# Performance work log

Measured on AMD Instinct MI355X. Metric: run time of the kernel, lower is better.

Reference implementation:

```python
"""Hybrid conditioned decoder block: parallel S5 state-space branch and stick-breaking attention branch merged by per-channel sigmoid gates, followed by a SwiGLU FFN. Every sub-layer is modulated adaLN-style by a per-sequence conditioning vector.

Inputs:  x (BATCH, SEQ, D_MODEL) float32, c (BATCH, D_MODEL) float32, plus learned parameters (stacked with a leading DEPTH axis).
Output:  (BATCH, SEQ, D_MODEL) float32.
"""
import math
import jax, jax.numpy as jnp
from jax import lax
import numpy as np

D_MODEL = 1024
BATCH = 4
SEQ = 4096
DEPTH = 1

S5_WIDTH = D_MODEL // 2
S5_GROUP = 16
S5_GROUPS = S5_WIDTH // S5_GROUP
S5_STATE = 64
ATTN_HEADS = 8
HEAD_DIM = 64
ATTN_WIDTH = ATTN_HEADS * HEAD_DIM
Q_BLOCK = 128
FFN_HIDDEN = int(math.ceil(8 * D_MODEL / 3 / 256)) * 256
N_ADA = 6
RMS_EPS = 1e-6
IN_SIZES = (S5_WIDTH, ATTN_WIDTH, ATTN_WIDTH, ATTN_WIDTH, D_MODEL, D_MODEL)
IN_SPLITS = tuple(int(s) for s in np.cumsum(IN_SIZES)[:-1])
IN_WIDTH = int(sum(IN_SIZES))


def rmsnorm(x, g):
    xf = x.astype(jnp.float32)
    xf = xf * lax.rsqrt(jnp.mean(xf * xf, axis=-1, keepdims=True) + RMS_EPS)
    return (xf * g.astype(jnp.float32)).astype(x.dtype)


def modulate(h, shift, scale):
    return h * (1.0 + scale) + shift


def _linear_recurrence(e1, e2):
    a1, b1 = e1
    a2, b2 = e2
    return a2 * a1, a2 * b1 + b2


def s5_branch(u, lam_re, lam_im, log_dt, b_re, b_im, c_re, c_im, d_skip, w_glu, b_glu):
    """u: (B, T, S5_WIDTH) -> (B, T, S5_WIDTH). Grouped MIMO complex-diagonal SSM with ZOH, then GLU."""
    bsz, seq, _ = u.shape
    uf = u.astype(jnp.float32).reshape(bsz, seq, S5_GROUPS, S5_GROUP)
    lam = lax.complex(lam_re.astype(jnp.float32), lam_im.astype(jnp.float32))
    dt = jnp.exp(log_dt.astype(jnp.float32))[:, None]
    lam_bar = jnp.exp(lam * dt)
    b = lax.complex(b_re.astype(jnp.float32), b_im.astype(jnp.float32))
    b_bar = ((lam_bar - 1.0) / lam)[..., None] * b
    bu = jnp.einsum('btgi,gpi->btgp', uf.astype(jnp.complex64), b_bar)
    a = jnp.broadcast_to(lam_bar, bu.shape)
    _, states = lax.associative_scan(_linear_recurrence, (a, bu), axis=1)
    cmat = lax.complex(c_re.astype(jnp.float32), c_im.astype(jnp.float32))
    y = jnp.einsum('btgp,gip->btgi', states, cmat).real + d_skip.astype(jnp.float32) * uf
    y = jax.nn.gelu(y.reshape(bsz, seq, S5_WIDTH))
    y = y * jax.nn.sigmoid(y @ w_glu.astype(jnp.float32) + b_glu.astype(jnp.float32))
    return y.astype(u.dtype)


def stick_breaking_attention(q, k, v):
    """q, k, v: (B, T, ATTN_WIDTH). Strictly causal stick-breaking attention swept in 128-query blocks."""
    bsz, seq, _ = q.shape
    n_blocks = seq // Q_BLOCK
    scale = 1.0 / math.sqrt(HEAD_DIM)
    qh = q.astype(jnp.float32).reshape(bsz, n_blocks, Q_BLOCK, ATTN_HEADS, HEAD_DIM)
    qh = qh.transpose(1, 0, 3, 2, 4)
    kh = k.astype(jnp.float32).reshape(bsz, seq, ATTN_HEADS, HEAD_DIM).transpose(0, 2, 1, 3)
    vh = v.astype(jnp.float32).reshape(bsz, seq, ATTN_HEADS, HEAD_DIM).transpose(0, 2, 1, 3)
    starts = jnp.arange(n_blocks, dtype=jnp.int32) * Q_BLOCK
    key_pos = jnp.arange(seq, dtype=jnp.int32)[None, :]

    def one_block(args):
        qb, t0 = args
        z = jnp.einsum('bhqd,bhkd->bhqk', qb, kh) * scale
        q_pos = t0 + jnp.arange(Q_BLOCK, dtype=jnp.int32)[:, None]
        mask = key_pos < q_pos
        log_not = jnp.where(mask, jax.nn.log_sigmoid(-z), 0.0)
        suffix = lax.cumsum(log_not, axis=3, reverse=True) - log_not
        weights = jnp.where(mask, jnp.exp(jax.nn.log_sigmoid(z) + suffix), 0.0)
        return jnp.einsum('bhqk,bhkd->bhqd', weights, vh)

    out = lax.map(one_block, (qh, starts))
    out = out.transpose(1, 0, 3, 2, 4).reshape(bsz, seq, ATTN_WIDTH)
    return out.astype(q.dtype)


def setup_inputs(seed: int = 0) -> dict:
    key = jax.random.key(seed)
    ks = jax.random.split(key, 26)
    f32 = jnp.float32
    D, L, G, P, GS = D_MODEL, DEPTH, S5_GROUPS, S5_STATE, S5_GROUP

    def nrm(k, shape, s):
        return jax.random.normal(k, shape, f32) * s

    return {
        "x": nrm(ks[0], (BATCH, SEQ, D), 1.0),
        "c": nrm(ks[1], (BATCH, D), 1.0),
        "w_ada": nrm(ks[2], (L, D, N_ADA * D), 0.1 * D ** -0.5),
        "b_ada": nrm(ks[3], (L, N_ADA * D), 0.1),
        "norm1_g": 1.0 + nrm(ks[4], (L, D), 0.01),
        "w_in": nrm(ks[5], (L, D, IN_WIDTH), D ** -0.5),
        "lam_re": -0.5 + nrm(ks[6], (L, G, P), 0.01),
        "lam_im": jnp.pi * jnp.arange(P, dtype=f32)[None, None, :] + nrm(ks[7], (L, G, P), 0.01),
        "log_dt": jax.random.uniform(ks[8], (L, G), f32, math.log(1e-3), math.log(1e-1)),
        "b_re": nrm(ks[9], (L, G, P, GS), (2.0 * GS) ** -0.5),
        "b_im": nrm(ks[10], (L, G, P, GS), (2.0 * GS) ** -0.5),
        "c_re": nrm(ks[11], (L, G, GS, P), (2.0 * P) ** -0.5),
        "c_im": nrm(ks[12], (L, G, GS, P), (2.0 * P) ** -0.5),
        "d_skip": nrm(ks[13], (L, G, GS), 1.0),
        "w_glu": nrm(ks[14], (L, S5_WIDTH, S5_WIDTH), S5_WIDTH ** -0.5),
        "b_glu": nrm(ks[15], (L, S5_WIDTH), 0.02),
        "w_a": nrm(ks[16], (L, S5_WIDTH, D), S5_WIDTH ** -0.5),
        "w_b": nrm(ks[17], (L, ATTN_WIDTH, D), ATTN_WIDTH ** -0.5),
        "w_o": nrm(ks[18], (L, D, D), D ** -0.5),
        "norm2_g": 1.0 + nrm(ks[19], (L, D), 0.01),
        "w_ffn_gate": nrm(ks[20], (L, D, FFN_HIDDEN), D ** -0.5),
        "w_ffn_up": nrm(ks[21], (L, D, FFN_HIDDEN), D ** -0.5),
        "w_ffn_down": nrm(ks[22], (L, FFN_HIDDEN, D), FFN_HIDDEN ** -0.5),
        "norm_f_g": 1.0 + nrm(ks[23], (D,), 0.01),
    }


def reference(x, c, w_ada, b_ada, norm1_g, w_in, lam_re, lam_im, log_dt, b_re, b_im, c_re, c_im,
              d_skip, w_glu, b_glu, w_a, w_b, w_o, norm2_g, w_ffn_gate, w_ffn_up, w_ffn_down, norm_f_g):
    cond = jax.nn.silu(c)
    for l in range(DEPTH):
        mod = (cond @ w_ada[l] + b_ada[l])[:, None, :]
        sh1, sc1, g1, sh2, sc2, g2 = jnp.split(mod, N_ADA, axis=-1)

        h = modulate(rmsnorm(x, norm1_g[l]), sh1, sc1)
        proj = h @ w_in[l]
        u, q, k, v, gate_a, gate_b = jnp.split(proj, IN_SPLITS, axis=-1)
        y_a = s5_branch(u, lam_re[l], lam_im[l], log_dt[l], b_re[l], b_im[l], c_re[l], c_im[l],
                        d_skip[l], w_glu[l], b_glu[l]) @ w_a[l]
        y_b = stick_breaking_attention(q, k, v) @ w_b[l]
        merged = (jax.nn.sigmoid(gate_a) * y_a + jax.nn.sigmoid(gate_b) * y_b) @ w_o[l]
        x = x + g1 * merged

        h = modulate(rmsnorm(x, norm2_g[l]), sh2, sc2)
        ffn = (jax.nn.silu(h @ w_ffn_gate[l]) * (h @ w_ffn_up[l])) @ w_ffn_down[l]
        x = x + g2 * ffn
    return rmsnorm(x, norm_f_g)
```

## Files before the change

### kernel.hip

```cpp
#include <hip/hip_runtime.h>
#include <hip/hip_cooperative_groups.h>
#include <cstdio>
#include <cstdint>
namespace cg = cooperative_groups;
namespace pg8 {
#define PG8_LAS __attribute__((address_space(3)))
typedef unsigned short bf16_t;
typedef short bf16x8 __attribute__((ext_vector_type(8)));
typedef float f32x4 __attribute__((ext_vector_type(4)));
typedef unsigned u32x4 __attribute__((ext_vector_type(4)));
constexpr int BM = 256, BK = 64, HALF = 128, HTB = HALF * BK * 2  , STAGE_BYTES = 8 * HTB, NXCD = 8, WGM = 8;

__host__ __device__ __forceinline__ int lds_byte(int r, int c) { const int st = (r >> 4) * 2 + (c >> 5), rr = r & 15, cc = c & 31, ob = rr * 64 + cc * 2; return st * 1024 + (ob ^ (((ob >> 9) & 1) << 5)); }
__host__ __device__ __forceinline__ void stage_rc(int b, int& R, int& C) { const int st = b / 1024, sb = b % 1024, swz = sb ^ (((sb >> 9) & 1) << 5); R = (st >> 1) * 16 + swz / 64; C = (st & 1) * 32 + (swz % 64) / 2; }
__host__ __device__ __forceinline__ int perm32(int rho) { const int n = rho >> 4, i = rho & 15; return 8 * (i >> 2) + 4 * n + (i & 3); }

struct Unit { int pm, pn; };
struct Gemm { const bf16_t* A; const bf16_t* Bt; int M, N, K; };

struct StaticOrder {
    int nM, nN, nwg, G, c;
    __host__ __device__ void init(int M, int N, int G_, int c_) { nM = M / BM; nN = N / BM; nwg = nM * nN; G = G_; c = c_; }
    __host__ __device__ bool next(int i, Unit& u) const {
        const long L = (long)i * G + c; if (L >= nwg) return false;
// ... 96 lines not shown
        }
        if constexpr (ALIGN_EPI) { if (wr == 0) PG8_BAR; }
        if constexpr (!Epi::AFTER_DRAIN) { E(acc, cur, wr, wc, fr, fq); S.done(cur); }
        if (!has_next) break;
#pragma unroll
        for (int a = 0; a < 2; ++a)
#pragma unroll
            for (int b = 0; b < 2; ++b)
#pragma unroll
                for (int m = 0; m < 4; ++m)
#pragma unroll
                    for (int n = 0; n < 2; ++n) acc[a][b][m][n] = (f32x4){0.f, 0.f, 0.f, 0.f};
        cur = nxt; cA = nA; cB = nB; ++ui;
        if constexpr (ALIGN_EPI) { if (wr == 1) PG8_BAR; }
    }
    PG8_WAIT_V(0);
    if constexpr (!ALIGN_EPI) { if (wr == 0) PG8_BAR; }
    PG8_BAR;
    if constexpr (Epi::AFTER_DRAIN) { E.fused(acc, cur, wr, wc, fr, fq, lds, wid, lane); S.done(cur); }
#undef PG8_SA
#undef PG8_SB
#undef PG8_STAGE
#undef PG8_LDA
#undef PG8_LDB
#undef PG8_MMA
#undef PG8_WAIT_V
#undef PG8_WAIT_L
#undef PG8_BAR
#undef PG8_SCHED
}
__device__ __forceinline__ float fsigmoid(float x) { return __builtin_amdgcn_rcpf(1.0f + __expf(-x)); }
__device__ __forceinline__ float bf_lo(unsigned w) { return __uint_as_float(w << 16); }
__device__ __forceinline__ float bf_hi(unsigned w) { return __uint_as_float(w & 0xffff0000u); }
__device__ __forceinline__ u32x4 pack8(const f32x4& v0, const f32x4& v1) { u32x4 w; w.x = cvt_pk_bf16(v0[0], v0[1]); w.y = cvt_pk_bf16(v0[2], v0[3]); w.z = cvt_pk_bf16(v1[0], v1[1]); w.w = cvt_pk_bf16(v1[2], v1[3]); return w; }
__device__ __forceinline__ void unpack8(const u32x4& w, f32x4& v0, f32x4& v1) { v0 = (f32x4){bf_lo(w.x), bf_hi(w.x), bf_lo(w.y), bf_hi(w.y)}; v1 = (f32x4){bf_lo(w.z), bf_hi(w.z), bf_lo(w.w), bf_hi(w.w)}; }

struct EpiProj { static constexpr bool PERM = true, AFTER_DRAIN = false; bf16_t* O;
    __device__ __forceinline__ void operator()(const f32x4 (&acc)[2][2][4][2], const Unit& u, int wr, int wc, int fr, int fq) const {
        const int row0 = u.pm * BM + wr * 64 + fr, col0 = u.pn * BM + wc * 32 + 8 * fq;
        const int mode = (u.pn >= 8) ? 2 : ((u.pn == 2 || u.pn == 3) ? 1 : 0);
#pragma unroll
        for (int ai = 0; ai < 2; ++ai)
#pragma unroll
            for (int m = 0; m < 4; ++m) { bf16_t* rowp = O + (size_t)(row0 + ai * HALF + m * 16) * 4096 + col0;
#pragma unroll
                for (int bj = 0; bj < 2; ++bj) { f32x4 v0 = acc[ai][bj][m][0], v1 = acc[ai][bj][m][1];
                    if (mode == 1) { v0 = v0 * 0.125f; v1 = v1 * 0.125f; }
                    else if (mode == 2) {
#pragma unroll
                        for (int j = 0; j < 4; ++j) { v0[j] = fsigmoid(v0[j]); v1[j] = fsigmoid(v1[j]); } }
                    *(u32x4*)(rowp + bj * HALF) = pack8(v0, v1); } }
    }
};
struct EpiGLU { static constexpr bool PERM = true, AFTER_DRAIN = false; const bf16_t* Y; bf16_t* O; const float* bias;
    __device__ __forceinline__ void operator()(const f32x4 (&acc)[2][2][4][2], const Unit& u, int wr, int wc, int fr, int fq) const {
        const int row0 = u.pm * BM + wr * 64 + fr, col0 = u.pn * BM + wc * 32 + 8 * fq;
#pragma unroll
        for (int ai = 0; ai < 2; ++ai)
#pragma unroll
            for (int m = 0; m < 4; ++m) { const size_t off = (size_t)(row0 + ai * HALF + m * 16) * 512 + col0;
#pragma unroll
                for (int bj = 0; bj < 2; ++bj) { const f32x4 b0 = *(const f32x4*)(bias + col0 + bj * HALF), b1 = *(const f32x4*)(bias + col0 + bj * HALF + 4);
                    f32x4 y0, y1; unpack8(*(const u32x4*)(Y + off + bj * HALF), y0, y1);
                    f32x4 v0 = acc[ai][bj][m][0] + b0, v1 = acc[ai][bj][m][1] + b1;
#pragma unroll
                    for (int j = 0; j < 4; ++j) { v0[j] = y0[j] * fsigmoid(v0[j]); v1[j] = y1[j] * fsigmoid(v1[j]); }
                    *(u32x4*)(O + off + bj * HALF) = pack8(v0, v1); } }
    }
};
template <bool ADD> struct EpiMerge { static constexpr bool PERM = true, AFTER_DRAIN = false; const bf16_t* Gt; bf16_t* O;
    __device__ __forceinline__ void operator()(const f32x4 (&acc)[2][2][4][2], const Unit& u, int wr, int wc, int fr, int fq) const {
        const int row0 = u.pm * BM + wr * 64 + fr, col0 = u.pn * BM + wc * 32 + 8 * fq;
#pragma unroll
        for (int ai = 0; ai < 2; ++ai)
#pragma unroll
            for (int m = 0; m < 4; ++m) { const size_t row = (size_t)(row0 + ai * HALF + m * 16);
#pragma unroll
                for (int bj = 0; bj < 2; ++bj) { f32x4 g0, g1; unpack8(*(const u32x4*)(Gt + row * 4096 + col0 + bj * HALF), g0, g1);
                    f32x4 v0 = acc[ai][bj][m][0] * g0, v1 = acc[ai][bj][m][1] * g1;
                    if (ADD) { f32x4 t0, t1; unpack8(*(const u32x4*)(O + row * 1024 + col0 + bj * HALF), t0, t1); v0 = v0 + t0; v1 = v1 + t1; }
                    *(u32x4*)(O + row * 1024 + col0 + bj * HALF) = pack8(v0, v1); } }
    }
};
struct EpiResid { static constexpr bool PERM = false, AFTER_DRAIN = false; const float* base; float* out; const float* gvec;
    __device__ __forceinline__ void operator()(const f32x4 (&acc)[2][2][4][2], const Unit& u, int wr, int wc, int fr, int fq) const {
        const int row0 = u.pm * BM + wr * 64 + fr, col0 = u.pn * BM + wc * 32 + 4 * fq;
        const float* gb = gvec + (size_t)(u.pm >> 4) * 6144;
        f32x4 gv[2][2];
#pragma unroll
        for (int bj = 0; bj < 2; ++bj)
#pragma unroll
            for (int n = 0; n < 2; ++n) gv[bj][n] = *(const f32x4*)(gb + col0 + bj * HALF + n * 16);
#pragma unroll
        for (int ai = 0; ai < 2; ++ai)
#pragma unroll
            for (int m = 0; m < 4; ++m) { const size_t off = (size_t)(row0 + ai * HALF + m * 16) * 1024 + col0;
#pragma unroll
                for (int bj = 0; bj < 2; ++bj)
#pragma unroll
                    for (int n = 0; n < 2; ++n) { const f32x4 b = *(const f32x4*)(base + off + bj * HALF + n * 16);
                        *(f32x4*)(out + off + bj * HALF + n * 16) = b + gv[bj][n] * acc[ai][bj][m][n]; } }
    }
};
struct EpiSwiGLU { static constexpr bool PERM = true, AFTER_DRAIN = false; bf16_t* O;
    __device__ __forceinline__ void operator()(const f32x4 (&acc)[2][2][4][2], const Unit& u, int wr, int wc, int fr, int fq) const {
        const int row0 = u.pm * BM + wr * 64 + fr, col0 = u.pn * HALF + wc * 32 + 8 * fq;
#pragma unroll
        for (int ai = 0; ai < 2; ++ai)
#pragma unroll
            for (int m = 0; m < 4; ++m) { f32x4 v0, v1;
#pragma unroll
                for (int j = 0; j < 4; ++j) { const float g0 = acc[ai][0][m][0][j], g1 = acc[ai][0][m][1][j];
                    v0[j] = g0 * fsigmoid(g0) * acc[ai][1][m][0][j]; v1[j] = g1 * fsigmoid(g1) * acc[ai][1][m][1][j]; }
                *(u32x4*)(O + (size_t)(row0 + ai * HALF + m * 16) * 2816 + col0) = pack8(v0, v1); }
    }
};
}

using pg8::bf16_t; using pg8::bf16x8; using pg8::f32x4; using pg8::u32x4;
#define LAS __attribute__((address_space(3)))
typedef float f32x16 __attribute__((ext_vector_type(16)));
constexpr int BATCH = 4, T = 4096, D = 1024, M = BATCH * T, NIN = 4096, FF = 2816, SG = 32, SP = 64, SW = 512, NCH = 64  ;
constexpr float RMS_EPS = 1e-6f;
constexpr float STICK_THETA = 40.0f;
constexpr size_t MiB = 1u << 20;
constexpr size_t WS_MOD = 0, WS_LBAR = 128 * 1024, WS_BBAR = 256 * 1024, WS_BAR = 512 * 1024, BAR_BYTES = 16384;
constexpr size_t WS_WIN = 1 * MiB, WS_WGLU = 9 * MiB, WS_WA = 10 * MiB, WS_WB = 11 * MiB, WS_WO = 12 * MiB, WS_WGU = 14 * MiB, WS_WD = 25 * MiB;
constexpr size_t WS_H = 32 * MiB;
constexpr size_t WS_PROJ = 64 * MiB;
constexpr size_t WS_ATTN = 192 * MiB, WS_YSSM = 208 * MiB, WS_S5OUT = 224 * MiB, WS_ENDS = 240 * MiB, WS_END = 244 * MiB;
constexpr int LDS_BYTES = 131072 + 1024;

struct Args {
    const float *x, *c, *w_ada, *b_ada, *norm1_g, *w_in, *lam_re, *lam_im, *log_dt, *b_re, *b_im, *c_re, *c_im, *d_skip, *w_glu, *b_glu, *w_a, *w_b, *w_o, *norm2_g, *w_gate, *w_up, *w_down, *norm_f_g;
    float* out; unsigned char* ws;
};

__device__ __forceinline__ unsigned f2bf(float f) { unsigned u = __float_as_uint(f); return (u + 0x7fffu + ((u >> 16) & 1u)) >> 16; }
__device__ __forceinline__ unsigned pk2(float lo, float hi) { return f2bf(lo) | (f2bf(hi) << 16); }
__device__ __forceinline__ float bf2f(unsigned short b) { return __uint_as_float(((unsigned)b) << 16); }
#define LDS_WAIT() asm volatile("s_waitcnt lgkmcnt(0)" ::: "memory")
__device__ __forceinline__ float wave_sum(float v) {
#pragma unroll
    for (int o = 1; o < 64; o <<= 1) v += __shfl_xor(v, o);
    return v;
}

#define GAS __attribute__((address_space(1)))
#define XB_TMO      128
#define XB_XCNT(j)  (256  + 64 * (j))
#define XB_XSUB(j)  (1280 + 64 * (j))
#define XB_XGEN(j)  (2304 + 64 * (j))
#define XB_TOP      3328
#define XB_TOPGEN   3392
#define XCD_BAR_WORDS 3456
#define XB_SPIN_CAP (1u << 18)

__device__ __forceinline__ unsigned xb_ld(unsigned* p)              { return __hip_atomic_load(p, __ATOMIC_RELAXED, __HIP_MEMORY_SCOPE_AGENT); }
__device__ __forceinline__ unsigned xb_add(unsigned* p, unsigned v) { return __hip_atomic_fetch_add(p, v, __ATOMIC_RELAXED, __HIP_MEMORY_SCOPE_AGENT); }
__device__ __forceinline__ unsigned xb_xcc_id() { return (unsigned)__builtin_amdgcn_s_getreg((3 << 11) | 20) & 0xFu; }
#define XB_SPIN(cond, bar) do { unsigned _sp = 0; while (cond) { __builtin_amdgcn_s_sleep(1); \
    if ((++_sp & 255u) == 0u) { if (xb_ld(&(bar)[XB_TMO])) break; if (_sp > XB_SPIN_CAP) { atomicAdd(&(bar)[XB_TMO], 1u); break; } } } } while (0)

struct XcdBarrier {
    unsigned* bar; unsigned x;
    volatile LAS unsigned* st;
};

__device__ __forceinline__ XcdBarrier xcd_barrier_post(unsigned* bar, volatile LAS unsigned* st) {
    XcdBarrier b; b.bar = bar; b.x = xb_xcc_id(); b.st = st;
    if (threadIdx.x == 0) (void)xb_add(&bar[XB_XCNT(b.x)], 1u);
    return b;
}
__device__ __forceinline__ void xcd_barrier_complete(unsigned* bar, unsigned x, unsigned& nloc, unsigned& nx) {
    const unsigned G = gridDim.x * gridDim.y * gridDim.z;
    unsigned sum, cnt, mine, sp = 0u;
    for (;;) {
        sum = 0u; cnt = 0u; mine = 0u;
#pragma unroll
        for (unsigned j = 0; j < 16; ++j) { const unsigned c = xb_ld(&bar[XB_XCNT(j)]); sum += c; cnt += (c > 0u) ? 1u : 0u; mine = (j == x) ? c : mine; }
        if (sum == G) break;
        __builtin_amdgcn_s_sleep(1);
        if ((++sp & 255u) == 0u) { if (xb_ld(&bar[XB_TMO])) break; if (sp > XB_SPIN_CAP) { atomicAdd(&bar[XB_TMO], 1u); break; } }
    }
    nloc = mine > 0u ? mine : 1u; nx = cnt > 0u ? cnt : 1u;
}

__device__ __forceinline__ void xcd_barrier(const XcdBarrier& b) {
    asm volatile("s_waitcnt vmcnt(0)" ::: "memory");
    __syncthreads();
    if (threadIdx.x == 0) {
        unsigned* bar = b.bar;
        __builtin_amdgcn_s_waitcnt(0);
        unsigned nloc = b.st[0], nx = b.st[1];
        if (nloc == 0u) { xcd_barrier_complete(bar, b.x, nloc, nx); b.st[0] = nloc; b.st[1] = nx; }
        const unsigned old = xb_add(&bar[XB_XSUB(b.x)], 1u);
        const unsigned gen = old / nloc;
        if (old + 1u == (gen + 1u) * nloc) {
            __builtin_amdgcn_fence(__ATOMIC_RELEASE, "agent");
            asm volatile("s_waitcnt vmcnt(0)" ::: "memory");
            const unsigned og = xb_add(&bar[XB_TOP], 1u);
            const unsigned tg = og / nx;
            if (og + 1u == (tg + 1u) * nx) xb_add(&bar[XB_TOPGEN], 1u);
            else XB_SPIN(xb_ld(&bar[XB_TOPGEN]) == tg, bar);
            __builtin_amdgcn_fence(__ATOMIC_ACQUIRE, "agent");
            xb_add(&bar[XB_XGEN(b.x)], 1u);
            asm volatile("s_waitcnt vmcnt(0)" ::: "memory");
        } else {
            XB_SPIN(xb_ld(&bar[XB_XGEN(b.x)]) == gen, bar);
            __builtin_amdgcn_fence(__ATOMIC_ACQUIRE, "agent");
            asm volatile("s_waitcnt vmcnt(0)" ::: "memory");
        }
    }
    __syncthreads();
}

__device__ __forceinline__ void transpose_item(const float* W, int K, int N, bf16_t* WT, int orow0, int k0, int n0, LAS float* scr, int lane) {
#pragma unroll 32
    for (int i = 0; i < 32; ++i) { const int kk = 2 * i + (lane >> 5); scr[kk * 33 + (lane & 31)] = W[(size_t)(k0 + kk) * N + n0 + (lane & 31)]; }
    LDS_WAIT();
    const int c = lane & 7;
#pragma unroll
    for (int j = 0; j < 4; ++j) { const int n = (lane >> 3) + 8 * j; const LAS float* s = scr + (8 * c) * 33 + n;
        u32x4 o; o.x = pk2(s[0 * 33], s[1 * 33]); o.y = pk2(s[2 * 33], s[3 * 33]); o.z = pk2(s[4 * 33], s[5 * 33]); o.w = pk2(s[6 * 33], s[7 * 33]);
        *(u32x4*)(WT + (size_t)(orow0 + n) * K + k0 + 8 * c) = o; }
    LDS_WAIT();
}
__device__ __forceinline__ void transpose_mat(const float* W, int K, int N, bf16_t* WT, int mode, int item, LAS float* scr, int lane) {
    const int nblk = N / 32, kb = item / nblk, nb = item % nblk, n0 = 32 * nb;
    const int orow0 = mode == 0 ? n0 : ((n0 >> 7) * 256 + (n0 & 127) + (mode == 2 ? 128 : 0));
    transpose_item(W, K, N, WT, orow0, 64 * kb, n0, scr, lane);
}

__device__ __forceinline__ bf16x8 pack_step8(float a0, float a1, float a2, float a3, float a4, float a5, float a6, float a7) {
    u32x4 p;
    asm volatile("v_cvt_pk_bf16_f32 %0, %4, %5\n\tv_cvt_pk_bf16_f32 %1, %6, %7\n\tv_cvt_pk_bf16_f32 %2, %8, %9\n\tv_cvt_pk_bf16_f32 %3, %10, %11\n\ts_nop 1"
                 : "=&v"(p[0]), "=&v"(p[1]), "=&v"(p[2]), "=&v"(p[3]) : "v"(a0), "v"(a1), "v"(a2), "v"(a3), "v"(a4), "v"(a5), "v"(a6), "v"(a7));
    return __builtin_bit_cast(bf16x8, p);
}
#define MFMA32(a, b, c) __builtin_amdgcn_mfma_f32_32x32x16_bf16((a), (b), (c), 0, 0, 0)
__device__ __forceinline__ void attn_item(const bf16_t* proj, bf16_t* attn, int item, int lane) {
    const int qt = item & 127, hd = (item >> 7) & 7, b = item >> 10;
    const int r = lane & 31, h = lane >> 5, q0 = qt * 32;
    const size_t rowbase = (size_t)b * T;
    bf16x8 qf[4];
    { const bf16_t* qp = proj + (rowbase + q0 + r) * NIN + 512 + hd * 64 + 8 * h;
#pragma unroll
      for (int s = 0; s < 4; ++s) qf[s] = *(const bf16x8*)(qp + 16 * s); }
    f32x16 o0, o1;
#pragma unroll
    for (int i = 0; i < 16; ++i) { o0[i] = 0.f; o1[i] = 0.f; }
    float R = 0.f;
    const int tq = q0 + r;
    for (int k0 = q0; k0 >= 0; k0 -= 32) {
        bf16x8 kf[4];
        { const bf16_t* kp = proj + (rowbase + k0 + r) * NIN + 1024 + hd * 64 + 8 * h;
#pragma unroll
          for (int s = 0; s < 4; ++s) kf[s] = *(const bf16x8*)(kp + 16 * s); }
        bf16x8 vf[2][2];
        { const bf16_t* vp = proj + (rowbase + k0 + 4 * h) * NIN + 1536 + hd * 64 + r;
#pragma unroll
          for (int mt = 0; mt < 2; ++mt)
#pragma unroll
            for (int s2 = 0; s2 < 2; ++s2)
#pragma unroll
              for (int j = 0; j < 8; ++j) vf[mt][s2][j] = (short)vp[(size_t)(16 * s2 + 8 * (j >> 2) + (j & 3)) * NIN + 32 * mt]; }
        f32x16 z;
#pragma unroll
        for (int i = 0; i < 16; ++i) z[i] = 0.f;
#pragma unroll
        for (int s = 0; s < 4; ++s) z = MFMA32(kf[s], qf[s], z);
        float sp[16], gs[4], og[4];
        const bool diag = (k0 == q0);
#pragma unroll
        for (int i = 0; i < 16; ++i) { const int key = k0 + (i & 3) + 8 * (i >> 2) + 4 * h; const float zz = z[i];
            const float s = fmaxf(zz, 0.f) + __logf(1.0f + __expf(-fabsf(zz)));
            sp[i] = (!diag || key < tq) ? s : 0.f; }
#pragma unroll
        for (int g = 0; g < 4; ++g) { gs[g] = (sp[4 * g] + sp[4 * g + 1]) + (sp[4 * g + 2] + sp[4 * g + 3]); og[g] = __shfl_xor(gs[g], 32); }
        float w[16]; float run = R;
#pragma unroll
        for (int g = 3; g >= 0; --g) { float a = run + (h == 0 ? og[g] : 0.f);
#pragma unroll
            for (int j = 3; j >= 0; --j) { const int i = 4 * g + j; const int key = k0 + j + 8 * g + 4 * h; a += sp[i];
                const float e = __expf(z[i] - a); w[i] = (!diag || key < tq) ? e : 0.f; }
            run += gs[g] + og[g]; }
        R = run;
        const bf16x8 w0 = pack_step8(w[0], w[1], w[2], w[3], w[4], w[5], w[6], w[7]);
        const bf16x8 w1 = pack_step8(w[8], w[9], w[10], w[11], w[12], w[13], w[14], w[15]);
        o0 = MFMA32(vf[0][0], w0, o0); o0 = MFMA32(vf[0][1], w1, o0);
        o1 = MFMA32(vf[1][0], w0, o1); o1 = MFMA32(vf[1][1], w1, o1);
        if (__all(R > STICK_THETA)) break;
    }
    bf16_t* op = attn + (rowbase + q0 + r) * SW + hd * 64 + 4 * h;
#pragma unroll
    for (int g = 0; g < 4; ++g) {
        uint2 a; a.x = pk2(o0[4 * g], o0[4 * g + 1]); a.y = pk2(o0[4 * g + 2], o0[4 * g + 3]); *(uint2*)(op + 8 * g) = a;
        uint2 c; c.x = pk2(o1[4 * g], o1[4 * g + 1]); c.y = pk2(o1[4 * g + 2], o1[4 * g + 3]); *(uint2*)(op + 32 + 8 * g) = c; }
}

__device__ __forceinline__ float gelu_tanh(float y) { const float t = 1.5957691216057308f * (y + 0.044715f * y * y * y); return y * __builtin_amdgcn_rcpf(1.0f + __expf(-t)); }
template <int PASS> __device__ __forceinline__ void s5_item(const Args& a, int item, LAS unsigned char* wl, int lane) {
    const int ch = item & 63, g = (item >> 6) & 31, b = item >> 11, gp = g * 64 + lane;
    const bf16_t* proj = (const bf16_t*)(a.ws + WS_PROJ);
    LAS float* ul = (LAS float*)wl;
    LAS unsigned short* Sl = (LAS unsigned short*)(wl + 4096);
    { const bf16_t* up = proj + ((size_t)(b * T + ch * 64 + lane)) * NIN + g * 16;
      const u32x4 a0 = *(const u32x4*)up, a1 = *(const u32x4*)(up + 8);
      f32x4 v0, v1, v2, v3; pg8::unpack8(a0, v0, v1); pg8::unpack8(a1, v2, v3);
      LAS f32x4* d = (LAS f32x4*)(ul + lane * 16); d[0] = v0; d[1] = v1; d[2] = v2; d[3] = v3; }
    const float* lb = (const float*)(a.ws + WS_LBAR);
    const float lr = lb[gp], li = lb[2048 + gp];
    float br[16], bi[16];
    { const f32x4* pr = (const f32x4*)((const float*)(a.ws + WS_BBAR) + (size_t)gp * 16); const f32x4* pi = (const f32x4*)((const float*)(a.ws + WS_BBAR) + 32768 + (size_t)gp * 16);
#pragma unroll
      for (int i = 0; i < 4; ++i) { const f32x4 x = pr[i], y = pi[i];
#pragma unroll
        for (int j = 0; j < 4; ++j) { br[4 * i + j] = x[j]; bi[4 * i + j] = y[j]; } } }
    float sr = 0.f, si = 0.f;
    float* ends_re = (float*)(a.ws + WS_ENDS); float* ends_im = ends_re + (size_t)BATCH * SG * NCH * SP;
    bf16x8 cf[4];
    f32x4 dsk;
    if (PASS == 1) {
        const float Lr = lb[4096 + gp], Li = lb[6144 + gp];
        const float* er = ends_re + ((size_t)(b * SG + g) * NCH) * SP + lane; const float* ei = ends_im + ((size_t)(b * SG + g) * NCH) * SP + lane;
        for (int c2 = 0; c2 < ch; c2 += 16) { float xr[16], xi[16];
#pragma unroll
            for (int i = 0; i < 16; ++i) { const int cc = (c2 + i < ch) ? (c2 + i) : (ch - 1); xr[i] = er[cc * SP]; xi[i] = ei[cc * SP]; }
#pragma unroll
            for (int i = 0; i < 16; ++i) { const bool ok = (c2 + i < ch); const float nr = Lr * sr - Li * si + xr[i], ni = Lr * si + Li * sr + xi[i]; sr = ok ? nr : sr; si = ok ? ni : si; } }
        const int i = lane & 15, fq = lane >> 4;
#pragma unroll
        for (int ks = 0; ks < 4; ++ks) { const float* src = (ks < 2 ? a.c_re : a.c_im) + ((size_t)(g * 16 + i)) * SP + 32 * (ks & 1) + 8 * fq;
            const f32x4 x0 = *(const f32x4*)src, x1 = *(const f32x4*)(src + 4); const float sg = ks < 2 ? 1.f : -1.f;
            u32x4 p; p.x = pk2(sg * x0[0], sg * x0[1]); p.y = pk2(sg * x0[2], sg * x0[3]); p.z = pk2(sg * x1[0], sg * x1[1]); p.w = pk2(sg * x1[2], sg * x1[3]);
            cf[ks] = __builtin_bit_cast(bf16x8, p); }
        dsk = *(const f32x4*)(a.d_skip + g * 16 + 4 * fq);
    }
    LDS_WAIT();
    for (int sub = 0; sub < 4; ++sub) {
#pragma unroll 4
        for (int tt = 0; tt < 16; ++tt) {
            const LAS f32x4* up4 = (const LAS f32x4*)(ul + (sub * 16 + tt) * 16);
            const f32x4 u0 = up4[0], u1 = up4[1], u2 = up4[2], u3 = up4[3];
            float bur = 0.f, bui = 0.f;
#pragma unroll
            for (int j = 0; j < 4; ++j) { bur += br[j] * u0[j]; bui += bi[j] * u0[j]; }
#pragma unroll
            for (int j = 0; j < 4; ++j) { bur += br[4 + j] * u1[j]; bui += bi[4 + j] * u1[j]; }
#pragma unroll
            for (int j = 0; j < 4; ++j) { bur += br[8 + j] * u2[j]; bui += bi[8 + j] * u2[j]; }
#pragma unroll
            for (int j = 0; j < 4; ++j) { bur += br[12 + j] * u3[j]; bui += bi[12 + j] * u3[j]; }
            const float nr = lr * sr - li * si + bur, ni = lr * si + li * sr + bui; sr = nr; si = ni;
            if (PASS == 1) { Sl[tt * 136 + lane] = (unsigned short)f2bf(sr); Sl[tt * 136 + 64 + lane] = (unsigned short)f2bf(si); }
        }
        if (PASS == 1) {
            LDS_WAIT();
            const int fr = lane & 15, fq = lane >> 4;
            f32x4 y = (f32x4){0.f, 0.f, 0.f, 0.f};
#pragma unroll
            for (int ks = 0; ks < 4; ++ks) { const bf16x8 af = *(const LAS bf16x8*)(Sl + fr * 136 + 32 * ks + 8 * fq);
                y = __builtin_amdgcn_mfma_f32_16x16x32_bf16(cf[ks], af, y, 0, 0, 0); }
            const f32x4 uu = *(const LAS f32x4*)(ul + (sub * 16 + fr) * 16 + 4 * fq);
            uint2 o; o.x = pk2(gelu_tanh(y[0] + dsk[0] * uu[0]), gelu_tanh(y[1] + dsk[1] * uu[1])); o.y = pk2(gelu_tanh(y[2] + dsk[2] * uu[2]), gelu_tanh(y[3] + dsk[3] * uu[3]));
            *(uint2*)((bf16_t*)(a.ws + WS_YSSM) + ((size_t)(b * T + ch * 64 + sub * 16 + fr)) * SW + g * 16 + 4 * fq) = o;
            LDS_WAIT();
        }
    }
    if (PASS == 0) { ends_re[(size_t)item * SP + lane] = sr; ends_im[(size_t)item * SP + lane] = si; }
}

__device__ __forceinline__ float row_ss(const f32x4 (&v)[4]) { float s = 0.f;
#pragma unroll
    for (int j = 0; j < 4; ++j) s += (v[j][0] * v[j][0] + v[j][1] * v[j][1]) + (v[j][2] * v[j][2] + v[j][3] * v[j][3]);
    return s; }
template <int MODE> __device__ __forceinline__ void norm_rows8(const float* xbase, bf16_t* obase, const float* gn, const float* shift, const float* scale, int lane) {
    f32x4 ca[4], cb[4];
#pragma unroll
    for (int j = 0; j < 4; ++j) { const f32x4 g = ((const f32x4*)gn)[lane + 64 * j];
        if (MODE == 0) { const f32x4 sc = ((const f32x4*)scale)[lane + 64 * j]; ca[j] = g * (sc + 1.0f); cb[j] = ((const f32x4*)shift)[lane + 64 * j]; } else { ca[j] = g; cb[j] = (f32x4){0.f, 0.f, 0.f, 0.f}; } }
#pragma unroll 1
    for (int r = 0; r < 8; r += 2) {
        const f32x4* x0 = (const f32x4*)(xbase + (size_t)r * D) + lane; const f32x4* x1 = (const f32x4*)(xbase + (size_t)(r + 1) * D) + lane;
        f32x4 v0[4], v1[4];
#pragma unroll
        for (int j = 0; j < 4; ++j) { v0[j] = x0[64 * j]; v1[j] = x1[64 * j]; }
        float s0 = row_ss(v0), s1 = row_ss(v1);
#pragma unroll
        for (int o = 1; o < 64; o <<= 1) { s0 += __shfl_xor(s0, o); s1 += __shfl_xor(s1, o); }
        const float r0 = 1.0f / sqrtf(s0 * (1.0f / D) + RMS_EPS), r1 = 1.0f / sqrtf(s1 * (1.0f / D) + RMS_EPS);
        if (MODE == 0) { uint2* o0 = (uint2*)(obase + (size_t)r * D) + lane; uint2* o1 = (uint2*)(obase + (size_t)(r + 1) * D) + lane;
#pragma unroll
            for (int j = 0; j < 4; ++j) { const f32x4 h0 = v0[j] * r0 * ca[j] + cb[j], h1 = v1[j] * r1 * ca[j] + cb[j];
                uint2 w0; w0.x = pk2(h0[0], h0[1]); w0.y = pk2(h0[2], h0[3]); o0[64 * j] = w0; uint2 w1; w1.x = pk2(h1[0], h1[1]); w1.y = pk2(h1[2], h1[3]); o1[64 * j] = w1; } }
        else { f32x4* o0 = (f32x4*)(xbase + (size_t)r * D) + lane; f32x4* o1 = (f32x4*)(xbase + (size_t)(r + 1) * D) + lane;
#pragma unroll
            for (int j = 0; j < 4; ++j) { o0[64 * j] = v0[j] * r0 * ca[j]; o1[64 * j] = v1[j] * r1 * ca[j]; } }
    }
}

__global__ void __launch_bounds__(512, 2) mega_fwd(Args a) {
    extern __shared__ __attribute__((aligned(16))) unsigned char lds_raw[];
    LAS unsigned char* lds = (LAS unsigned char*)lds_raw;
    cg::grid_group grid = cg::this_grid();
    if (a.ws == nullptr) grid.sync();
    const int tid = threadIdx.x, lane = tid & 63, wave = __builtin_amdgcn_readfirstlane(tid >> 6);
    const int Gd = gridDim.x, bx = blockIdx.x, gw = bx * 8 + wave, NGW = Gd * 8;
    unsigned char* ws = a.ws;
    { volatile LAS unsigned* st = (volatile LAS unsigned*)(lds + 131072); if (tid < 2) st[tid] = 0u; }
    __syncthreads();
    const XcdBarrier bar = xcd_barrier_post((unsigned*)(ws + WS_BAR), (volatile LAS unsigned*)(lds + 131072));
    float* mod = (float*)(ws + WS_MOD);
    bf16_t* Win_t = (bf16_t*)(ws + WS_WIN); bf16_t* Wglu_t = (bf16_t*)(ws + WS_WGLU); bf16_t* Wa_t = (bf16_t*)(ws + WS_WA); bf16_t* Wb_t = (bf16_t*)(ws + WS_WB);
    bf16_t* Wo_t = (bf16_t*)(ws + WS_WO); bf16_t* Wgu_t = (bf16_t*)(ws + WS_WGU); bf16_t* Wd_t = (bf16_t*)(ws + WS_WD);
    bf16_t* Hb = (bf16_t*)(ws + WS_H); bf16_t* proj = (bf16_t*)(ws + WS_PROJ); bf16_t* hidden = (bf16_t*)(ws + WS_PROJ);
    bf16_t* attn = (bf16_t*)(ws + WS_ATTN); bf16_t* yssm = (bf16_t*)(ws + WS_YSSM); bf16_t* s5out = (bf16_t*)(ws + WS_S5OUT);

    {
        LAS float* cond = (LAS float*)lds;
        LAS float* red = (LAS float*)(lds + 16384);
        if (bx < 192) {
            for (int i = tid; i < 4 * D; i += 512) { const float cv = a.c[i]; cond[i] = cv * __builtin_amdgcn_rcpf(1.0f + __expf(-cv)); }
            __syncthreads();
            for (int it = bx; it < 192; it += Gd) {
                const int j = it * 32 + (lane & 31), hf = lane >> 5; float acc[4] = {0.f, 0.f, 0.f, 0.f};
                const float* wp = a.w_ada + (size_t)(wave * 128 + hf) * 6144 + j; const LAS float* cp = cond + wave * 128 + hf;
#pragma unroll 16
                for (int k = 0; k < 64; ++k) { const float wv = wp[(size_t)(2 * k) * 6144];
#pragma unroll
                    for (int bb = 0; bb < 4; ++bb) acc[bb] += cp[bb * D + 2 * k] * wv; }
#pragma unroll
                for (int bb = 0; bb < 4; ++bb) { acc[bb] += __shfl_xor(acc[bb], 32); if (lane < 32) red[(wave * 4 + bb) * 32 + lane] = acc[bb]; }
                __syncthreads();
                if (tid < 128) { const int bb = tid >> 5, jj = it * 32 + (tid & 31); float sres = a.b_ada[jj];
#pragma unroll
                    for (int w = 0; w < 8; ++w) sres += red[(w * 4 + bb) * 32 + (tid & 31)];
                    mod[bb * 6144 + jj] = sres; }
                __syncthreads();
            }
        }
        { const int gp = bx * 512 + tid;
          if (gp < SG * SP) { const int g = gp >> 6;
            const float dt = expf(a.log_dt[g]), lr = a.lam_re[gp], li = a.lam_im[gp], zr = lr * dt, zi = li * dt;
            const float em = expm1f(zr), cs = cosf(zi), sn = sinf(zi), sh = sinf(0.5f * zi);
            const float m1r = em * cs - 2.0f * sh * sh, m1i = (em + 1.0f) * sn;
            const float lbr = 1.0f + m1r, lbi = m1i;
            const float inv = 1.0f / (lr * lr + li * li);
            const float cr = (m1r * lr + m1i * li) * inv, ci = (m1i * lr - m1r * li) * inv;
            float pr = lbr, pi = lbi;
#pragma unroll
            for (int k = 0; k < 6; ++k) { const float nr = pr * pr - pi * pi, ni = 2.0f * pr * pi; pr = nr; pi = ni; }
            float* lb = (float*)(ws + WS_LBAR); lb[gp] = lbr; lb[2048 + gp] = lbi; lb[4096 + gp] = pr; lb[6144 + gp] = pi;
            float* bbr = (float*)(ws + WS_BBAR) + (size_t)gp * 16; float* bbi = (float*)(ws + WS_BBAR) + 32768 + (size_t)gp * 16;
#pragma unroll
            for (int i = 0; i < 16; ++i) { const float xr = a.b_re[(size_t)gp * 16 + i], xi = a.b_im[(size_t)gp * 16 + i]; bbr[i] = cr * xr - ci * xi; bbi[i] = cr * xi + ci * xr; } } }
        LAS float* scr = (LAS float*)(lds + wave * 16384);
        constexpr int I_IN = (D / 64) * (NIN / 32), I_GLU = (SW / 64) * (SW / 32), I_A = (SW / 64) * (D / 32), I_O = (D / 64) * (D / 32), I_G = (D / 64) * (FF / 32), I_D = (FF / 64) * (D / 32);
        constexpr int NITEMS = I_IN + I_GLU + 2 * I_A + I_O + 2 * I_G + I_D;
        for (int it = gw; it < NITEMS; it += NGW) {
            int r = it;
            if (r < I_IN) { transpose_mat(a.w_in, D, NIN, Win_t, 0, r, scr, lane); continue; } r -= I_IN;
            if (r < I_GLU) { transpose_mat(a.w_glu, SW, SW, Wglu_t, 0, r, scr, lane); continue; } r -= I_GLU;
            if (r < I_A) { transpose_mat(a.w_a, SW, D, Wa_t, 0, r, scr, lane); continue; } r -= I_A;
            if (r < I_A) { transpose_mat(a.w_b, SW, D, Wb_t, 0, r, scr, lane); continue; } r -= I_A;
            if (r < I_O) { transpose_mat(a.w_o, D, D, Wo_t, 0, r, scr, lane); continue; } r -= I_O;
            if (r < I_G) { transpose_mat(a.w_gate, D, FF, Wgu_t, 1, r, scr, lane); continue; } r -= I_G;
            if (r < I_G) { transpose_mat(a.w_up, D, FF, Wgu_t, 2, r, scr, lane); continue; } r -= I_G;
            transpose_mat(a.w_down, FF, D, Wd_t, 0, r, scr, lane);
        }
    }
    xcd_barrier(bar);
    for (int m = gw * 8; m < M; m += NGW * 8) { const float* mb = mod + (size_t)(m >> 12) * 6144; norm_rows8<0>(a.x + (size_t)m * D, Hb + (size_t)m * D, a.norm1_g, mb, mb + 1024, lane); }
    xcd_barrier(bar);
    { pg8::Gemm g{Hb, Win_t, M, NIN, D}; pg8::StaticOrder S; S.init(M, NIN, Gd, bx); pg8::EpiProj E{proj};
      pg8::gemm_phase<pg8::EpiProj, pg8::StaticOrder, true, true>(lds, g, S, E); }
    xcd_barrier(bar);
    for (int it = gw; it < BATCH * 8 * (T / 32); it += NGW) attn_item(proj, attn, it, lane);
    for (int it = gw; it < BATCH * SG * NCH; it += NGW) s5_item<0>(a, it, lds + wave * 16384, lane);
    xcd_barrier(bar);
    for (int it = gw; it < BATCH * SG * NCH; it += NGW) s5_item<1>(a, it, lds + wave * 16384, lane);
    xcd_barrier(bar);
    { pg8::Gemm g{yssm, Wglu_t, M, SW, SW}; pg8::StaticOrder S; S.init(M, SW, Gd, bx); pg8::EpiGLU E{yssm, s5out, a.b_glu};
      pg8::gemm_phase<pg8::EpiGLU, pg8::StaticOrder, true, true>(lds, g, S, E); }
    xcd_barrier(bar);
    { pg8::Gemm g{s5out, Wa_t, M, D, SW}; pg8::StaticOrder S; S.init(M, D, Gd, bx); pg8::EpiMerge<false> E{proj + 2048, Hb};
      pg8::gemm_phase<pg8::EpiMerge<false>, pg8::StaticOrder, true, true>(lds, g, S, E); }
    { pg8::Gemm g{attn, Wb_t, M, D, SW}; pg8::StaticOrder S; S.init(M, D, Gd, bx); pg8::EpiMerge<true> E{proj + 3072, Hb};
      pg8::gemm_phase<pg8::EpiMerge<true>, pg8::StaticOrder, true, true>(lds, g, S, E); }
    xcd_barrier(bar);
    { pg8::Gemm g{Hb, Wo_t, M, D, D}; pg8::StaticOrder S; S.init(M, D, Gd, bx); pg8::EpiResid E{a.x, a.out, mod + 2 * 1024};
      pg8::gemm_phase<pg8::EpiResid, pg8::StaticOrder, true, true>(lds, g, S, E); }
    xcd_barrier(bar);
    for (int m = gw * 8; m < M; m += NGW * 8) { const float* mb = mod + (size_t)(m >> 12) * 6144; norm_rows8<0>(a.out + (size_t)m * D, Hb + (size_t)m * D, a.norm2_g, mb + 3 * 1024, mb + 4 * 1024, lane); }
    xcd_barrier(bar);
    { pg8::Gemm g{Hb, Wgu_t, M, 2 * FF, D}; pg8::StaticOrder S; S.init(M, 2 * FF, Gd, bx); pg8::EpiSwiGLU E{hidden};
      pg8::gemm_phase<pg8::EpiSwiGLU, pg8::StaticOrder, true, true>(lds, g, S, E); }
    xcd_barrier(bar);
    { pg8::Gemm g{hidden, Wd_t, M, D, FF}; pg8::StaticOrder S; S.init(M, D, Gd, bx); pg8::EpiResid E{a.out, a.out, mod + 5 * 1024};
      pg8::gemm_phase<pg8::EpiResid, pg8::StaticOrder, true, true>(lds, g, S, E); }
    xcd_barrier(bar);
    for (int m = gw * 8; m < M; m += NGW * 8) norm_rows8<1>(a.out + (size_t)m * D, nullptr, a.norm_f_g, nullptr, nullptr, lane);
}

extern "C" void kernel_launch(void* const* d_in, const int* in_sizes, int n_in, void* d_out, int out_size, void* d_ws, size_t ws_size, hipStream_t stream) {
    static int grid = 0;
    if (grid == 0) {
        if (n_in != 24 || ws_size < WS_END) { fprintf(stderr, "kernel_launch: unexpected inputs (n_in %d, ws %zu)\n", n_in, ws_size); grid = -1; return; }
        int dev = 0, cus = 0, per_cu = 0;
        hipGetDevice(&dev); hipDeviceGetAttribute(&cus, hipDeviceAttributeMultiprocessorCount, dev);
        if (hipFuncSetAttribute((const void*)mega_fwd, hipFuncAttributeMaxDynamicSharedMemorySize, LDS_BYTES) != hipSuccess) { fprintf(stderr, "kernel_launch: hipFuncSetAttribute failed\n"); grid = -1; return; }
        if (hipOccupancyMaxActiveBlocksPerMultiprocessor(&per_cu, (const void*)mega_fwd, 512, LDS_BYTES) != hipSuccess || per_cu < 1) { fprintf(stderr, "kernel_launch: occupancy query says %d\n", per_cu); per_cu = 1; }
        (void)hipGetLastError();
        grid = cus;
    }
    if (grid < 0) return;
    if (hipMemsetAsync((char*)d_ws + WS_BAR, 0, BAR_BYTES, stream) != hipSuccess) { fprintf(stderr, "kernel_launch: memset failed\n"); return; }
    Args a{};
    const float** ap = (const float**)&a;
    for (int i = 0; i < 24; ++i) ap[i] = (const float*)d_in[i];
    a.out = (float*)d_out; a.ws = (unsigned char*)d_ws;
    void* args[] = {&a};
    hipError_t e = hipLaunchCooperativeKernel((const void*)mega_fwd, dim3(grid), dim3(512), args, LDS_BYTES, stream);
    if (e != hipSuccess) fprintf(stderr, "cooperative launch failed: %s (grid %d)\n", hipGetErrorString(e), grid);
}
```

Measured before the change: 797.8 us.

## Compute S5 input projection B·u with MFMA and store B_bar in bf16

The per-timestep fp32 dot products of B_bar with u (16 multiply-adds each for the real and imaginary parts, read from an LDS copy of u) are replaced by 32x32 bf16 MFMAs over 32-timestep chunks. The results are redistributed across lanes with permlane32_swap so each lane feeds its own state's sequential recurrence. B_bar is now written to the workspace as bf16, and u and the skip values are read straight from global memory into registers, so u is no longer staged in LDS. This removes most of the scalar FMA work from the serial scan loop, at the cost of bf16 rounding on B_bar and u and higher register pressure from the 16-wide accumulators.

```diff
diff --git a/kernel.hip b/kernel.hip
--- a/kernel.hip
+++ b/kernel.hip
@@ -422,26 +422,28 @@
 __device__ __forceinline__ float gelu_tanh(float y) { const float t = 1.5957691216057308f * (y + 0.044715f * y * y * y); return y * __builtin_amdgcn_rcpf(1.0f + __expf(-t)); }
 template <int PASS> __device__ __forceinline__ void s5_item(const Args& a, int item, LAS unsigned char* wl, int lane) {
     const int ch = item & 63, g = (item >> 6) & 31, b = item >> 11, gp = g * 64 + lane;
+    const int r = lane & 31, h = lane >> 5;
     const bf16_t* proj = (const bf16_t*)(a.ws + WS_PROJ);
-    LAS float* ul = (LAS float*)wl;
-    LAS unsigned short* Sl = (LAS unsigned short*)(wl + 4096);
-    { const bf16_t* up = proj + ((size_t)(b * T + ch * 64 + lane)) * NIN + g * 16;
-      const u32x4 a0 = *(const u32x4*)up, a1 = *(const u32x4*)(up + 8);
-      f32x4 v0, v1, v2, v3; pg8::unpack8(a0, v0, v1); pg8::unpack8(a1, v2, v3);
-      LAS f32x4* d = (LAS f32x4*)(ul + lane * 16); d[0] = v0; d[1] = v1; d[2] = v2; d[3] = v3; }
+    LAS unsigned short* Sl = (LAS unsigned short*)wl;
     const float* lb = (const float*)(a.ws + WS_LBAR);
     const float lr = lb[gp], li = lb[2048 + gp];
-    float br[16], bi[16];
-    { const f32x4* pr = (const f32x4*)((const float*)(a.ws + WS_BBAR) + (size_t)gp * 16); const f32x4* pi = (const f32x4*)((const float*)(a.ws + WS_BBAR) + 32768 + (size_t)gp * 16);
-#pragma unroll
-      for (int i = 0; i < 4; ++i) { const f32x4 x = pr[i], y = pi[i];
-#pragma unroll
-        for (int j = 0; j < 4; ++j) { br[4 * i + j] = x[j]; bi[4 * i + j] = y[j]; } } }
+    bf16x8 bfr[4];
+    { const bf16_t* bb = (const bf16_t*)(a.ws + WS_BBAR);
+#pragma unroll
+      for (int nt = 0; nt < 4; ++nt) bfr[nt] = *(const bf16x8*)(bb + (nt >> 1) * 32768 + (size_t)(g * 64 + r + 32 * (nt & 1)) * 16 + 8 * h); }
+    const bf16_t* ubase = proj + ((size_t)(b * T + ch * 64)) * NIN + g * 16;
+    bf16x8 uf[2];
+#pragma unroll
+    for (int hc = 0; hc < 2; ++hc) uf[hc] = *(const bf16x8*)(ubase + (size_t)(hc * 32 + r) * NIN + 8 * h);
     float sr = 0.f, si = 0.f;
     float* ends_re = (float*)(a.ws + WS_ENDS); float* ends_im = ends_re + (size_t)BATCH * SG * NCH * SP;
     bf16x8 cf[4];
     f32x4 dsk;
+    uint2 usk[4];
+    const int fr = lane & 15, fq = lane >> 4;
     if (PASS == 1) {
+#pragma unroll
+        for (int sub = 0; sub < 4; ++sub) usk[sub] = *(const uint2*)(ubase + (size_t)(sub * 16 + fr) * NIN + 4 * fq);
         const float Lr = lb[4096 + gp], Li = lb[6144 + gp];
         const float* er = ends_re + ((size_t)(b * SG + g) * NCH) * SP + lane; const float* ei = ends_im + ((size_t)(b * SG + g) * NCH) * SP + lane;
         for (int c2 = 0; c2 < ch; c2 += 16) { float xr[16], xi[16];
@@ -449,43 +451,41 @@
             for (int i = 0; i < 16; ++i) { const int cc = (c2 + i < ch) ? (c2 + i) : (ch - 1); xr[i] = er[cc * SP]; xi[i] = ei[cc * SP]; }
 #pragma unroll
             for (int i = 0; i < 16; ++i) { const bool ok = (c2 + i < ch); const float nr = Lr * sr - Li * si + xr[i], ni = Lr * si + Li * sr + xi[i]; sr = ok ? nr : sr; si = ok ? ni : si; } }
-        const int i = lane & 15, fq = lane >> 4;
-#pragma unroll
-        for (int ks = 0; ks < 4; ++ks) { const float* src = (ks < 2 ? a.c_re : a.c_im) + ((size_t)(g * 16 + i)) * SP + 32 * (ks & 1) + 8 * fq;
+#pragma unroll
+        for (int ks = 0; ks < 4; ++ks) { const float* src = (ks < 2 ? a.c_re : a.c_im) + ((size_t)(g * 16 + fr)) * SP + 32 * (ks & 1) + 8 * fq;
             const f32x4 x0 = *(const f32x4*)src, x1 = *(const f32x4*)(src + 4); const float sg = ks < 2 ? 1.f : -1.f;
             u32x4 p; p.x = pk2(sg * x0[0], sg * x0[1]); p.y = pk2(sg * x0[2], sg * x0[3]); p.z = pk2(sg * x1[0], sg * x1[1]); p.w = pk2(sg * x1[2], sg * x1[3]);
             cf[ks] = __builtin_bit_cast(bf16x8, p); }
         dsk = *(const f32x4*)(a.d_skip + g * 16 + 4 * fq);
     }
-    LDS_WAIT();
-    for (int sub = 0; sub < 4; ++sub) {
-#pragma unroll 4
-        for (int tt = 0; tt < 16; ++tt) {
-            const LAS f32x4* up4 = (const LAS f32x4*)(ul + (sub * 16 + tt) * 16);
-            const f32x4 u0 = up4[0], u1 = up4[1], u2 = up4[2], u3 = up4[3];
-            float bur = 0.f, bui = 0.f;
-#pragma unroll
-            for (int j = 0; j < 4; ++j) { bur += br[j] * u0[j]; bui += bi[j] * u0[j]; }
-#pragma unroll
-            for (int j = 0; j < 4; ++j) { bur += br[4 + j] * u1[j]; bui += bi[4 + j] * u1[j]; }
-#pragma unroll
-            for (int j = 0; j < 4; ++j) { bur += br[8 + j] * u2[j]; bui += bi[8 + j] * u2[j]; }
-#pragma unroll
-            for (int j = 0; j < 4; ++j) { bur += br[12 + j] * u3[j]; bui += bi[12 + j] * u3[j]; }
-            const float nr = lr * sr - li * si + bur, ni = lr * si + li * sr + bui; sr = nr; si = ni;
-            if (PASS == 1) { Sl[tt * 136 + lane] = (unsigned short)f2bf(sr); Sl[tt * 136 + 64 + lane] = (unsigned short)f2bf(si); }
-        }
-        if (PASS == 1) {
-            LDS_WAIT();
-            const int fr = lane & 15, fq = lane >> 4;
-            f32x4 y = (f32x4){0.f, 0.f, 0.f, 0.f};
-#pragma unroll
-            for (int ks = 0; ks < 4; ++ks) { const bf16x8 af = *(const LAS bf16x8*)(Sl + fr * 136 + 32 * ks + 8 * fq);
-                y = __builtin_amdgcn_mfma_f32_16x16x32_bf16(cf[ks], af, y, 0, 0, 0); }
-            const f32x4 uu = *(const LAS f32x4*)(ul + (sub * 16 + fr) * 16 + 4 * fq);
-            uint2 o; o.x = pk2(gelu_tanh(y[0] + dsk[0] * uu[0]), gelu_tanh(y[1] + dsk[1] * uu[1])); o.y = pk2(gelu_tanh(y[2] + dsk[2] * uu[2]), gelu_tanh(y[3] + dsk[3] * uu[3]));
-            *(uint2*)((bf16_t*)(a.ws + WS_YSSM) + ((size_t)(b * T + ch * 64 + sub * 16 + fr)) * SW + g * 16 + 4 * fq) = o;
-            LDS_WAIT();
+#pragma unroll
+    for (int hc = 0; hc < 2; ++hc) {
+        f32x16 zero;
+#pragma unroll
+        for (int i = 0; i < 16; ++i) zero[i] = 0.f;
+        f32x16 yr0 = MFMA32(uf[hc], bfr[0], zero), yr1 = MFMA32(uf[hc], bfr[1], zero), yi0 = MFMA32(uf[hc], bfr[2], zero), yi1 = MFMA32(uf[hc], bfr[3], zero);
+#pragma unroll
+        for (int i = 0; i < 16; ++i) {
+            auto q = __builtin_amdgcn_permlane32_swap(__float_as_uint(yr0[i]), __float_as_uint(yr1[i]), false, false); yr0[i] = __uint_as_float(q[0]); yr1[i] = __uint_as_float(q[1]);
+            auto w = __builtin_amdgcn_permlane32_swap(__float_as_uint(yi0[i]), __float_as_uint(yi1[i]), false, false); yi0[i] = __uint_as_float(w[0]); yi1[i] = __uint_as_float(w[1]); }
+#pragma unroll
+        for (int sub = 0; sub < 2; ++sub) {
+#pragma unroll
+            for (int tt = 0; tt < 16; ++tt) { const int t = sub * 16 + tt, qd = t >> 3, wv = t & 7;
+                const float bur = wv < 4 ? yr0[4 * qd + wv] : yr1[4 * qd + wv - 4], bui = wv < 4 ? yi0[4 * qd + wv] : yi1[4 * qd + wv - 4];
+                const float nr = lr * sr - li * si + bur, ni = lr * si + li * sr + bui; sr = nr; si = ni;
+                if (PASS == 1) { Sl[tt * 136 + lane] = (unsigned short)f2bf(sr); Sl[tt * 136 + 64 + lane] = (unsigned short)f2bf(si); } }
+            if (PASS == 1) {
+                LDS_WAIT();
+                f32x4 y = (f32x4){0.f, 0.f, 0.f, 0.f};
+#pragma unroll
+                for (int ks = 0; ks < 4; ++ks) { const bf16x8 af = *(const LAS bf16x8*)(Sl + fr * 136 + 32 * ks + 8 * fq);
+                    y = __builtin_amdgcn_mfma_f32_16x16x32_bf16(cf[ks], af, y, 0, 0, 0); }
+                const uint2 uu = usk[hc * 2 + sub];
+                uint2 o; o.x = pk2(gelu_tanh(y[0] + dsk[0] * pg8::bf_lo(uu.x)), gelu_tanh(y[1] + dsk[1] * pg8::bf_hi(uu.x))); o.y = pk2(gelu_tanh(y[2] + dsk[2] * pg8::bf_lo(uu.y)), gelu_tanh(y[3] + dsk[3] * pg8::bf_hi(uu.y)));
+                *(uint2*)((bf16_t*)(a.ws + WS_YSSM) + ((size_t)(b * T + ch * 64 + hc * 32 + sub * 16 + fr)) * SW + g * 16 + 4 * fq) = o;
+                LDS_WAIT();
+            }
         }
     }
     if (PASS == 0) { ends_re[(size_t)item * SP + lane] = sr; ends_im[(size_t)item * SP + lane] = si; }
@@ -572,9 +572,9 @@
 #pragma unroll
             for (int k = 0; k < 6; ++k) { const float nr = pr * pr - pi * pi, ni = 2.0f * pr * pi; pr = nr; pi = ni; }
             float* lb = (float*)(ws + WS_LBAR); lb[gp] = lbr; lb[2048 + gp] = lbi; lb[4096 + gp] = pr; lb[6144 + gp] = pi;
-            float* bbr = (float*)(ws + WS_BBAR) + (size_t)gp * 16; float* bbi = (float*)(ws + WS_BBAR) + 32768 + (size_t)gp * 16;
-#pragma unroll
-            for (int i = 0; i < 16; ++i) { const float xr = a.b_re[(size_t)gp * 16 + i], xi = a.b_im[(size_t)gp * 16 + i]; bbr[i] = cr * xr - ci * xi; bbi[i] = cr * xi + ci * xr; } } }
+            bf16_t* bbr = (bf16_t*)(ws + WS_BBAR) + (size_t)gp * 16; bf16_t* bbi = (bf16_t*)(ws + WS_BBAR) + 32768 + (size_t)gp * 16;
+#pragma unroll
+            for (int i = 0; i < 16; ++i) { const float xr = a.b_re[(size_t)gp * 16 + i], xi = a.b_im[(size_t)gp * 16 + i]; bbr[i] = (bf16_t)f2bf(cr * xr - ci * xi); bbi[i] = (bf16_t)f2bf(cr * xi + ci * xr); } } }
         LAS float* scr = (LAS float*)(lds + wave * 16384);
         constexpr int I_IN = (D / 64) * (NIN / 32), I_GLU = (SW / 64) * (SW / 32), I_A = (SW / 64) * (D / 32), I_O = (D / 64) * (D / 32), I_G = (D / 64) * (FF / 32), I_D = (FF / 64) * (D / 32);
         constexpr int NITEMS = I_IN + I_GLU + 2 * I_A + I_O + 2 * I_G + I_D;
```

Result: faster. 739.2 us (-7.3%).
